# Optimization experiments

Measured on AMD Instinct MI355X. Metric: run time of the kernel, lower is better.

The kernel has to match this reference:

```python
"""Hybrid bidirectional encoder trunk: DEPTH layers, each a macaron pair of half-step SwiGLU FFNs around a parallel-branch token mixer.

Per layer l:
  h = x + 0.5 * SwiGLU_a(RMSNorm(x))
  u = RMSNorm(h)
  [q | k | v | p | g_a | g_b] = u @ W_in                  (single combined input projection)
  y_a = WindowedGQA(rope_partial(q), rope_partial(k), v, sink) @ W_branch_attn   (|i-j| <= 128, banded blocks)
  y_b = MultiScalePool(p) @ W_branch_pool                 (centred windows 2/4/8/16, mean - self)
  h = h + (sigmoid(g_a) * y_a + sigmoid(g_b) * y_b) @ W_out
  x = h + 0.5 * SwiGLU_b(RMSNorm(h))
out = RMSNorm_final(x)

Inputs: x (BATCH, SEQ, D_MODEL) float32 plus per-layer weights stacked on a leading DEPTH axis.
Output: (BATCH, SEQ, D_MODEL).
"""
import jax, jax.numpy as jnp
from jax import lax
import numpy as np

D_MODEL = 1024
BATCH = 4
SEQ = 8192
DEPTH = 2

N_HEADS = 8
N_KV_HEADS = 2
HEAD_DIM = 64
GQA_GROUP = N_HEADS // N_KV_HEADS
ATTN_WIDTH = N_HEADS * HEAD_DIM
KV_WIDTH = N_KV_HEADS * HEAD_DIM
WINDOW = 128
BLOCK = 128
ROPE_THETA = 500000.0
ROT_DIM = HEAD_DIM // 4
POOL_SIZES = (2, 4, 8, 16)
POOL_WIDTH = D_MODEL // 2
POOL_GROUP = POOL_WIDTH // len(POOL_SIZES)
N_BRANCHES = 2
IN_WIDTH = ATTN_WIDTH + 2 * KV_WIDTH + POOL_WIDTH + N_BRANCHES * D_MODEL
D_FF = 2816
EPS = 1e-6


def rms_norm(x, g):
    x32 = x.astype(jnp.float32)
    y = x32 * lax.rsqrt(jnp.mean(x32 * x32, axis=-1, keepdims=True) + EPS)
    return (y * g.astype(jnp.float32)).astype(x.dtype)


def swiglu(u, w1, w3, w2):
    return (jax.nn.silu(u @ w1) * (u @ w3)) @ w2


def rope_tables(s):
    inv_freq = 1.0 / (ROPE_THETA ** (jnp.arange(0, ROT_DIM, 2, dtype=jnp.float32) / ROT_DIM))
    ang = jnp.arange(s, dtype=jnp.float32)[:, None] * inv_freq[None, :]
    return jnp.cos(ang), jnp.sin(ang)


def partial_rope(t, cos, sin):
    half = ROT_DIM // 2
    t32 = t.astype(jnp.float32)
    t1 = t32[..., :half]
    t2 = t32[..., half:ROT_DIM]
    c = cos[None, :, None, :]
    s = sin[None, :, None, :]
    rot = jnp.concatenate([t1 * c - t2 * s, t2 * c + t1 * s, t32[..., ROT_DIM:]], axis=-1)
    return rot.astype(t.dtype)


def banded_blocks(t):
    b, s = t.shape[0], t.shape[1]
    nb = s // BLOCK
    tp = jnp.pad(t, ((0, 0), (BLOCK, BLOCK), (0, 0), (0, 0)))
    parts = [tp[:, i * BLOCK:i * BLOCK + s].reshape(b, nb, BLOCK, t.shape[2], t.shape[3]) for i in range(3)]
    return jnp.concatenate(parts, axis=2)


def windowed_gqa(q, k, v, sink):
    b, s = q.shape[0], q.shape[1]
    nb = s // BLOCK
    qb = q.reshape(b, nb, BLOCK, N_KV_HEADS, GQA_GROUP, HEAD_DIM)
    kb = banded_blocks(k)
    vb = banded_blocks(v)
    scores = jnp.einsum('bnqhgd,bnkhd->bhgnqk', qb, kb).astype(jnp.float32) * (HEAD_DIM ** -0.5)
    blk = jnp.arange(nb)[:, None, None]
    qpos = blk * BLOCK + jnp.arange(BLOCK)[None, :, None]
    kpos = blk * BLOCK - BLOCK + jnp.arange(3 * BLOCK)[None, None, :]
    valid = (jnp.abs(qpos - kpos) <= WINDOW) & (kpos >= 0) & (kpos < s)
    scores = jnp.where(valid, scores, -1e30)
    sink_logit = jnp.broadcast_to(
        sink.astype(jnp.float32).reshape(1, N_KV_HEADS, GQA_GROUP, 1, 1, 1), scores.shape[:-1] + (1,))
    probs = jax.nn.softmax(jnp.concatenate([scores, sink_logit], axis=-1), axis=-1)[..., :-1]
    out = jnp.einsum('bhgnqk,bnkhd->bnqhgd', probs.astype(v.dtype), vb)
    return out.reshape(b, s, ATTN_WIDTH)


def multiscale_pool(p, pool_w, pool_scale):
    b, s, _ = p.shape
    p32 = p.astype(jnp.float32)
    cs = jnp.concatenate([jnp.zeros((b, 1, POOL_WIDTH), jnp.float32), jnp.cumsum(p32, axis=1)], axis=1)
    t = jnp.arange(s)
    outs = []
    for gi, w in enumerate(POOL_SIZES):
        sl = slice(gi * POOL_GROUP, (gi + 1) * POOL_GROUP)
        lo = jnp.clip(t - w // 2, 0, s)
        hi = jnp.clip(t + w // 2, 0, s)
        cnt = (hi - lo).astype(jnp.float32)[None, :, None]
        csg = cs[..., sl]
        mean = (jnp.take(csg, hi, axis=1) - jnp.take(csg, lo, axis=1)) / cnt
        outs.append(mean - p32[..., sl])
    pooled = jnp.stack(outs, axis=2).astype(p.dtype)
    mixed = jnp.einsum('bsgc,gcd->bsgd', pooled, pool_w).reshape(b, s, POOL_WIDTH)
    return mixed * pool_scale


def token_mixer(u, w_in, b_gate, attn_sink, pool_w, pool_scale, w_br_attn, w_br_pool, w_out, cos, sin):
    b, s, _ = u.shape
    proj = u @ w_in
    splits = np.cumsum([ATTN_WIDTH, KV_WIDTH, KV_WIDTH, POOL_WIDTH, D_MODEL]).tolist()
    q, k, v, p, ga, gb = jnp.split(proj, splits, axis=-1)
    q = partial_rope(q.reshape(b, s, N_HEADS, HEAD_DIM), cos, sin)
    k = partial_rope(k.reshape(b, s, N_KV_HEADS, HEAD_DIM), cos, sin)
    v = v.reshape(b, s, N_KV_HEADS, HEAD_DIM)
    y_attn = windowed_gqa(q, k, v, attn_sink) @ w_br_attn
    y_pool = multiscale_pool(p, pool_w, pool_scale) @ w_br_pool
    gate_a = jax.nn.sigmoid(ga + b_gate[:D_MODEL])
    gate_b = jax.nn.sigmoid(gb + b_gate[D_MODEL:])
    return (gate_a * y_attn + gate_b * y_pool) @ w_out


def _w(key, shape, fan_in):
    return jax.random.normal(key, shape, jnp.float32) * (fan_in ** -0.5)


def _gain(key, shape):
    return 1.0 + 0.05 * jax.random.normal(key, shape, jnp.float32)


def setup_inputs(seed: int = 0) -> dict:
    key = jax.random.key(seed)
    ks = jax.random.split(key, 22)
    L = DEPTH
    return {
        "x": jax.random.normal(ks[0], (BATCH, SEQ, D_MODEL), jnp.float32),
        "ffn1_norm": _gain(ks[1], (L, D_MODEL)),
        "ffn1_w1": _w(ks[2], (L, D_MODEL, D_FF), D_MODEL),
        "ffn1_w3": _w(ks[3], (L, D_MODEL, D_FF), D_MODEL),
        "ffn1_w2": _w(ks[4], (L, D_FF, D_MODEL), D_FF),
        "mix_norm": _gain(ks[5], (L, D_MODEL)),
        "w_in": _w(ks[6], (L, D_MODEL, IN_WIDTH), D_MODEL),
        "b_gate": 0.02 * jax.random.normal(ks[7], (L, N_BRANCHES * D_MODEL), jnp.float32),
        "attn_sink": 0.5 * jax.random.normal(ks[8], (L, N_HEADS), jnp.float32),
        "pool_w": _w(ks[9], (L, len(POOL_SIZES), POOL_GROUP, POOL_GROUP), POOL_GROUP),
        "pool_scale": _gain(ks[10], (L, POOL_WIDTH)),
        "w_branch_attn": _w(ks[11], (L, ATTN_WIDTH, D_MODEL), ATTN_WIDTH),
        "w_branch_pool": _w(ks[12], (L, POOL_WIDTH, D_MODEL), POOL_WIDTH),
        "w_out": _w(ks[13], (L, D_MODEL, D_MODEL), D_MODEL),
        "ffn2_norm": _gain(ks[14], (L, D_MODEL)),
        "ffn2_w1": _w(ks[15], (L, D_MODEL, D_FF), D_MODEL),
        "ffn2_w3": _w(ks[16], (L, D_MODEL, D_FF), D_MODEL),
        "ffn2_w2": _w(ks[17], (L, D_FF, D_MODEL), D_FF),
        "final_norm": _gain(ks[18], (D_MODEL,)),
    }


def reference(x, ffn1_norm, ffn1_w1, ffn1_w3, ffn1_w2, mix_norm, w_in, b_gate, attn_sink, pool_w,
              pool_scale, w_branch_attn, w_branch_pool, w_out, ffn2_norm, ffn2_w1, ffn2_w3, ffn2_w2,
              final_norm):
    cos, sin = rope_tables(x.shape[1])
    h = x
    for l in range(DEPTH):
        h = h + 0.5 * swiglu(rms_norm(h, ffn1_norm[l]), ffn1_w1[l], ffn1_w3[l], ffn1_w2[l])
        h = h + token_mixer(rms_norm(h, mix_norm[l]), w_in[l], b_gate[l], attn_sink[l], pool_w[l],
                            pool_scale[l], w_branch_attn[l], w_branch_pool[l], w_out[l], cos, sin)
        h = h + 0.5 * swiglu(rms_norm(h, ffn2_norm[l]), ffn2_w1[l], ffn2_w3[l], ffn2_w2[l])
    return rms_norm(h, final_norm)
```

## Files before the change

kernel.hip:

```cpp
#include <hip/hip_runtime.h>
#include <hip/hip_cooperative_groups.h>
#include <cstdio>
#include <cstdint>
namespace cg = cooperative_groups;
namespace pg8 {
#define PG8_LAS __attribute__((address_space(3)))
typedef unsigned short bf16_t;
typedef short bf16x8 __attribute__((ext_vector_type(8)));
typedef float f32x4 __attribute__((ext_vector_type(4)));
typedef unsigned u32x4 __attribute__((ext_vector_type(4)));
constexpr int BM = 256, BK = 64, HALF = 128, HTB = HALF * BK * 2  , STAGE_BYTES = 8 * HTB, NXCD = 8, WGM = 8;

__host__ __device__ __forceinline__ int lds_byte(int r, int c) { const int st = (r >> 4) * 2 + (c >> 5), rr = r & 15, cc = c & 31, ob = rr * 64 + cc * 2; return st * 1024 + (ob ^ (((ob >> 9) & 1) << 5)); }
__host__ __device__ __forceinline__ void stage_rc(int b, int& R, int& C) { const int st = b / 1024, sb = b % 1024, swz = sb ^ (((sb >> 9) & 1) << 5); R = (st >> 1) * 16 + swz / 64; C = (st & 1) * 32 + (swz % 64) / 2; }
__host__ __device__ __forceinline__ int perm32(int rho) { const int n = rho >> 4, i = rho & 15; return 8 * (i >> 2) + 4 * n + (i & 3); }

struct Unit { int pm, pn; };
struct Gemm { const bf16_t* A; const bf16_t* Bt; int M, N, K; size_t a_gap = 0; };

struct StaticOrder {
    int nM, nN, nwg, G, c;
    __host__ __device__ void init(int M, int N, int G_, int c_) { nM = M / BM; nN = N / BM; nwg = nM * nN; G = G_; c = c_; }
    __host__ __device__ bool next(int i, Unit& u) const {
        const long L = (long)i * G + c; if (L >= nwg) return false;
// ... 171 lines not shown
                        o[0] += bf_lo(zw.x); o[1] += bf_hi(zw.x); o[2] += bf_lo(zw.y); o[3] += bf_hi(zw.y);
                        o[4] += bf_lo(zw.z); o[5] += bf_hi(zw.z); o[6] += bf_lo(zw.w); o[7] += bf_hi(zw.w);
                    }
                    u32x4 w; w.x = cvt_pk_bf16(o[0], o[1]); w.y = cvt_pk_bf16(o[2], o[3]); w.z = cvt_pk_bf16(o[4], o[5]); w.w = cvt_pk_bf16(o[6], o[7]);
                    *(PG8_GAS u32x4*)zp = w;
                }
                if (m == 3) asm volatile("" ::: "memory");
            }
    }
};
template <class Epi, class Sched, bool ALIGN_EPI = false, bool SP2 = false>
__device__ __forceinline__ void gemm_phase(PG8_LAS unsigned char* lds, const Gemm g, const Sched& S, const Epi& E) {
    int tid_ = threadIdx.x; asm volatile("" : "+v"(tid_)); const int tid = tid_, wid = __builtin_amdgcn_readfirstlane(tid >> 6), lane = tid & 63, wr = wid >> 2, wc = wid & 3, fr = lane & 15, fq = lane >> 4;
    const int K = g.K, nt = K / BK;
    unsigned voffA[2], voffB[2];
#pragma unroll
    for (int i = 0; i < 2; ++i) { int R, C; stage_rc(tid * 16 + i * 8192, R, C); const int Rb = Epi::PERM ? ((R & ~31) + perm32(R & 31)) : R;
        voffA[i] = (unsigned)(R * K + C) * 2u; voffB[i] = (unsigned)(Rb * K + C) * 2u; }
    const size_t kstep = (size_t)(BK * 2);
    const size_t hstep = (size_t)HALF * K * 2;
    const size_t tstep = 2 * hstep;
    const unsigned ldsw = (unsigned)wid * 1024u;
    const int aoff = lds_byte(wr * 64 + fr, fq * 8), boff = lds_byte(wc * 32 + fr, fq * 8);
#define PG8_SA(b, h) (((b) * 2 + (h)) * HTB)
#define PG8_SB(b, h) ((4 + (b) * 2 + (h)) * HTB)
#define PG8_STAGE(bufoff, gbase, voff) do { _Pragma("unroll") for (int _i = 0; _i < 2; ++_i) \
        __builtin_amdgcn_global_load_lds((const unsigned*)((const char*)(gbase) + (voff)[_i]), (PG8_LAS unsigned*)(lds + (bufoff) + ldsw + _i * 8192), 16, 0, 0); } while (0)
#define PG8_LDA(dst, b, h) do { _Pragma("unroll") for (int m = 0; m < 4; ++m) _Pragma("unroll") for (int k = 0; k < 2; ++k) dst[m][k] = *(const PG8_LAS bf16x8*)(lds + PG8_SA(b, h) + aoff + m * 2048 + k * 1024); } while (0)
#define PG8_LDB(dst, b, h) do { _Pragma("unroll") for (int n = 0; n < 2; ++n) _Pragma("unroll") for (int k = 0; k < 2; ++k) dst[n][k] = *(const PG8_LAS bf16x8*)(lds + PG8_SB(b, h) + boff + n * 2048 + k * 1024); } while (0)
#define PG8_MMA(ai, bj, At, Bt) do { __builtin_amdgcn_s_setprio(1); _Pragma("unroll") for (int m = 0; m < 4; ++m) _Pragma("unroll") for (int n = 0; n < 2; ++n) _Pragma("unroll") for (int k = 0; k < 2; ++k) \
        acc[ai][bj][m][n] = __builtin_amdgcn_mfma_f32_16x16x32_bf16(Bt[n][k], At[m][k], acc[ai][bj][m][n], 0, 0, 0); __builtin_amdgcn_s_setprio(0); } while (0)
#define PG8_WAIT_V(n) asm volatile("s_waitcnt vmcnt(" #n ")" ::: "memory")
#define PG8_WAIT_L(n) asm volatile("s_waitcnt lgkmcnt(" #n ")" ::: "memory")
#define PG8_BAR __builtin_amdgcn_s_barrier()
#define PG8_SCHED __builtin_amdgcn_sched_barrier(0)
    Unit cur, nxt; int ui = 0;
    if (!S.next(0, cur)) return;
    f32x4 acc[2][2][4][2];
#pragma unroll
    for (int a = 0; a < 2; ++a)
#pragma unroll
        for (int b = 0; b < 2; ++b)
#pragma unroll
            for (int m = 0; m < 4; ++m)
#pragma unroll
                for (int n = 0; n < 2; ++n) acc[a][b][m][n] = (f32x4){0.f, 0.f, 0.f, 0.f};
    bf16x8 At[4][2], B0[2][2], B1[2][2];
    const char* cA = (const char*)g.A + (size_t)cur.pm * tstep + (size_t)(cur.pm >> 4) * g.a_gap; const char* cB = (const char*)g.Bt + (size_t)cur.pn * tstep;
    S.a_ready(cur);
    if constexpr (SP2) {
        PG8_STAGE(PG8_SB(0, 0), cB, voffB); PG8_STAGE(PG8_SB(0, 1), cB + hstep, voffB); PG8_STAGE(PG8_SA(0, 0), cA, voffA); PG8_STAGE(PG8_SA(0, 1), cA + hstep, voffA);
        if (wr == 1) PG8_BAR;
        PG8_WAIT_V(2); PG8_BAR;
        PG8_STAGE(PG8_SB(1, 0), cB + kstep, voffB); PG8_STAGE(PG8_SA(1, 0), cA + kstep, voffA); PG8_STAGE(PG8_SB(1, 1), cB + hstep + kstep, voffB);
        PG8_WAIT_V(6); PG8_BAR;
    } else {
        PG8_STAGE(PG8_SB(0, 0), cB, voffB); PG8_STAGE(PG8_SA(0, 0), cA, voffA); PG8_STAGE(PG8_SB(0, 1), cB + hstep, voffB); PG8_STAGE(PG8_SA(0, 1), cA + hstep, voffA);
        if (wr == 1) PG8_BAR;
        PG8_WAIT_V(4); PG8_BAR;
        PG8_STAGE(PG8_SB(1, 0), cB + kstep, voffB); PG8_STAGE(PG8_SA(1, 0), cA + kstep, voffA); PG8_STAGE(PG8_SB(1, 1), cB + hstep + kstep, voffB);
        PG8_WAIT_V(6); PG8_BAR;
    }
    for (;;) {
        const bool has_next = S.next(ui + 1, nxt);
        const char* nA = has_next ? (const char*)g.A + (size_t)nxt.pm * tstep + (size_t)(nxt.pm >> 4) * g.a_gap : cA; const char* nB = has_next ? (const char*)g.Bt + (size_t)nxt.pn * tstep : cB;
        for (int t = 0; t < nt; t += 2) {
            const bool last = (t == nt - 2);
            const char* a1 = cA + (size_t)(t + 1) * kstep;
            const char* a2 = last ? nA : cA + (size_t)(t + 2) * kstep; const char* b2 = last ? nB : cB + (size_t)(t + 2) * kstep;
            const char* a3 = a2 + kstep; const char* b3 = b2 + kstep;
            if (last && has_next) S.a_ready(nxt);
            if constexpr (SP2) {
            PG8_LDB(B0, 0, 0); PG8_LDB(B1, 0, 1); PG8_SCHED; PG8_LDA(At, 0, 0); PG8_STAGE(PG8_SA(1, 1), a1 + hstep, voffA);
            PG8_WAIT_V(8); PG8_WAIT_L(0); PG8_BAR; PG8_MMA(0, 0, At, B0); PG8_MMA(0, 1, At, B1); PG8_BAR; PG8_SCHED;
            PG8_LDA(At, 0, 1); PG8_STAGE(PG8_SB(0, 0), b2, voffB); PG8_STAGE(PG8_SB(0, 1), b2 + hstep, voffB); PG8_STAGE(PG8_SA(0, 0), a2, voffA);
            PG8_WAIT_V(8); PG8_WAIT_L(0); PG8_BAR; PG8_MMA(1, 0, At, B0); PG8_MMA(1, 1, At, B1); PG8_BAR; PG8_SCHED;
            PG8_LDB(B0, 1, 0); PG8_LDB(B1, 1, 1); PG8_SCHED; PG8_LDA(At, 1, 0); PG8_STAGE(PG8_SA(0, 1), a2 + hstep, voffA);
            PG8_WAIT_V(8); PG8_WAIT_L(0); PG8_BAR; PG8_MMA(0, 0, At, B0); PG8_MMA(0, 1, At, B1); PG8_BAR; PG8_SCHED;
            PG8_LDA(At, 1, 1); PG8_STAGE(PG8_SB(1, 0), b3, voffB); PG8_STAGE(PG8_SB(1, 1), b3 + hstep, voffB); PG8_STAGE(PG8_SA(1, 0), a3, voffA);
            PG8_WAIT_V(8); PG8_WAIT_L(0); PG8_BAR; PG8_MMA(1, 0, At, B0); PG8_MMA(1, 1, At, B1); PG8_BAR; PG8_SCHED;
            } else {
            PG8_LDB(B0, 0, 0); PG8_SCHED; PG8_LDA(At, 0, 0); PG8_STAGE(PG8_SA(1, 1), a1 + hstep, voffA);
            PG8_WAIT_L(8); PG8_BAR; PG8_WAIT_L(0); PG8_MMA(0, 0, At, B0); PG8_BAR; PG8_SCHED;
            PG8_LDB(B1, 0, 1); PG8_STAGE(PG8_SB(0, 0), b2, voffB);
            PG8_BAR; PG8_WAIT_L(0); PG8_MMA(0, 1, At, B1); PG8_BAR;
            PG8_LDA(At, 0, 1); PG8_STAGE(PG8_SA(0, 0), a2, voffA);
            PG8_BAR; PG8_WAIT_L(0); PG8_MMA(1, 0, At, B0); PG8_BAR; PG8_SCHED;
            PG8_STAGE(PG8_SB(0, 1), b2 + hstep, voffB);
            PG8_WAIT_V(6); PG8_BAR; PG8_MMA(1, 1, At, B1); PG8_BAR;
            PG8_LDB(B0, 1, 0); PG8_SCHED; PG8_LDA(At, 1, 0); PG8_STAGE(PG8_SA(0, 1), a2 + hstep, voffA);
            PG8_WAIT_L(8); PG8_BAR; PG8_WAIT_L(0); PG8_MMA(0, 0, At, B0); PG8_BAR; PG8_SCHED;
            PG8_LDB(B1, 1, 1); PG8_STAGE(PG8_SB(1, 0), b3, voffB);
            PG8_BAR; PG8_WAIT_L(0); PG8_MMA(0, 1, At, B1); PG8_BAR;
            PG8_LDA(At, 1, 1); PG8_STAGE(PG8_SA(1, 0), a3, voffA);
            PG8_BAR; PG8_WAIT_L(0); PG8_MMA(1, 0, At, B0); PG8_BAR; PG8_SCHED;
            PG8_STAGE(PG8_SB(1, 1), b3 + hstep, voffB);
            PG8_WAIT_V(6); PG8_BAR; PG8_MMA(1, 1, At, B1); PG8_BAR;
            }
        }
        if constexpr (ALIGN_EPI) { if (wr == 0) PG8_BAR; }
        if constexpr (!Epi::AFTER_DRAIN) { E(acc, cur, wr, wc, fr, fq); S.done(cur); }
        if (!has_next) break;
#pragma unroll
        for (int a = 0; a < 2; ++a)
#pragma unroll
            for (int b = 0; b < 2; ++b)
#pragma unroll
                for (int m = 0; m < 4; ++m)
#pragma unroll
                    for (int n = 0; n < 2; ++n) acc[a][b][m][n] = (f32x4){0.f, 0.f, 0.f, 0.f};
        cur = nxt; cA = nA; cB = nB; ++ui;
        if constexpr (ALIGN_EPI) { if (wr == 1) PG8_BAR; }
    }
    PG8_WAIT_V(0);
    if constexpr (!ALIGN_EPI) { if (wr == 0) PG8_BAR; }
    PG8_BAR;
    if constexpr (Epi::AFTER_DRAIN) { E.fused(acc, cur, wr, wc, fr, fq, lds, wid, lane); S.done(cur); }
#undef PG8_SA
#undef PG8_SB
#undef PG8_STAGE
#undef PG8_LDA
#undef PG8_LDB
#undef PG8_MMA
#undef PG8_WAIT_V
#undef PG8_WAIT_L
#undef PG8_BAR
#undef PG8_SCHED
}
}
#define GAS __attribute__((address_space(1)))
#define LAS __attribute__((address_space(3)))
typedef unsigned short bf16;
typedef unsigned u32x4 __attribute__((ext_vector_type(4)));
typedef unsigned u32x2 __attribute__((ext_vector_type(2)));
typedef float f32x4 __attribute__((ext_vector_type(4)));
typedef short bf16x8 __attribute__((ext_vector_type(8)));
constexpr int NWAVES = 8, NTHR = 512;
constexpr int BATCH = 4, SEQ = 8192, D = 1024, M = BATCH * SEQ, FF = 2816, NUP = 2 * FF, INW = 3328, DEPTH = 2;
constexpr int C_Q = 0, C_K = 512, C_V = 640, C_P = 768, C_GA = 1280, C_GB = 2304;
constexpr int LDS_BYTES = 147456;
constexpr size_t MiB = 1u << 20;
constexpr size_t WS_CTL = 0;
constexpr size_t WS_TAB = 1 * MiB;
constexpr size_t WS_BIAS = 1 * MiB + 512 * 1024;
constexpr size_t WS_SSQ = 2 * MiB;
constexpr size_t WS_W = 4 * MiB;
constexpr size_t W_UP = (size_t)NUP * D * 2, W_DN = (size_t)D * FF * 2, W_IN = (size_t)INW * D * 2, W_BR = (size_t)D * 512 * 2, W_OUT = (size_t)D * D * 2;
constexpr size_t LW_UP1 = 0, LW_DN1 = LW_UP1 + W_UP, LW_IN = LW_DN1 + W_DN, LW_BA = LW_IN + W_IN, LW_BP = LW_BA + W_BR, LW_OUT = LW_BP + W_BR, LW_UP2 = LW_OUT + W_OUT, LW_DN2 = LW_UP2 + W_UP, LW = LW_DN2 + W_DN;
static_assert(LW % 256 == 0 && WS_W + 2 * LW <= 100 * MiB, "weights");
constexpr size_t WS_HB = 100 * MiB;
constexpr size_t OUT_AO = 0, OUT_PL = 32 * MiB;
constexpr size_t WS_R1 = 164 * MiB;
constexpr size_t WS_Z = 372 * MiB;
constexpr size_t WS_END = 436 * MiB;
static_assert(WS_R1 + (size_t)M * INW * 2 <= WS_Z, "ws map");
constexpr size_t G_GAP = (size_t)4096 * (INW - FF) * 2;

__device__ __forceinline__ unsigned f2bf(float f) { unsigned u = __builtin_bit_cast(unsigned, f); return (u + 0x7fffu + ((u >> 16) & 1u)) >> 16; }
__device__ __forceinline__ unsigned pk2(float lo, float hi) { return f2bf(lo) | (f2bf(hi) << 16); }
__device__ __forceinline__ float bflo(unsigned w) { return __uint_as_float(w << 16); }
__device__ __forceinline__ float bfhi(unsigned w) { return __uint_as_float(w & 0xffff0000u); }
__device__ __forceinline__ void unpack8(const u32x4 w, float (&x)[8]) { x[0] = bflo(w.x); x[1] = bfhi(w.x); x[2] = bflo(w.y); x[3] = bfhi(w.y); x[4] = bflo(w.z); x[5] = bfhi(w.z); x[6] = bflo(w.w); x[7] = bfhi(w.w); }
__device__ __forceinline__ u32x4 pack8(const float (&x)[8]) { u32x4 w; w.x = pk2(x[0], x[1]); w.y = pk2(x[2], x[3]); w.z = pk2(x[4], x[5]); w.w = pk2(x[6], x[7]); return w; }
__device__ __forceinline__ float wave_sum(float v) {
#pragma unroll
    for (int o = 1; o < 64; o <<= 1) v += __shfl_xor(v, o);
    return v;
}
#define LDS_WAIT() asm volatile("s_waitcnt lgkmcnt(0)" ::: "memory")

__device__ __forceinline__ void transpose_item(const float* W, int K, int N, bf16* WT, const float* gk, int il, LAS float* scr, int item, int lane) {
    const int nblk = N / 32, kb = item / nblk, nb = item % nblk, k0 = 64 * kb, n0 = 32 * nb;
    const GAS float* Wg = (const GAS float*)W + (size_t)k0 * N + n0 + (lane & 31); const GAS float* gg = (const GAS float*)gk + k0;
    float v[32];
#pragma unroll
    for (int i = 0; i < 32; ++i) v[i] = Wg[(size_t)(2 * i + (lane >> 5)) * N];
    if (gk) {
#pragma unroll
        for (int i = 0; i < 32; ++i) v[i] *= gg[2 * i + (lane >> 5)];
    }
#pragma unroll
    for (int i = 0; i < 32; ++i) scr[(2 * i + (lane >> 5)) * 33 + (lane & 31)] = v[i];
    LDS_WAIT(); asm volatile("" ::: "memory");
    const int c = lane & 7;
#pragma unroll
    for (int j = 0; j < 4; ++j) { const int n = (lane >> 3) + 8 * j; const LAS float* s = scr + (8 * c) * 33 + n;
        u32x4 o; o.x = pk2(s[0 * 33], s[1 * 33]); o.y = pk2(s[2 * 33], s[3 * 33]); o.z = pk2(s[4 * 33], s[5 * 33]); o.w = pk2(s[6 * 33], s[7 * 33]);
        const int nn = n0 + n, drow = il < 0 ? nn : 256 * (nn >> 7) + (nn & 127) + il;
        *(GAS u32x4*)(WT + (size_t)drow * K + k0 + 8 * c) = o; }
    LDS_WAIT(); asm volatile("" ::: "memory");
}
struct Args { const float* in[19]; float* out; unsigned char* ws; int lo, hi; };
__device__ __forceinline__ void prep_phase(const Args& P, LAS unsigned char* lds, int gw, int NGW, int lane, int gtid, int NT, int parts) {
    LAS float* scr = (LAS float*)(lds + (threadIdx.x >> 6) * 16384);
    constexpr int I_UP = (D / 64) * (FF / 32), I_DN = (FF / 64) * (D / 32), I_IN = (D / 64) * (INW / 32), I_BA = (512 / 64) * (D / 32), I_OUT = (D / 64) * (D / 32);
    constexpr int I_LAYER = 4 * I_UP + 2 * I_DN + I_IN + I_BA + I_OUT;
    if (parts & 1) for (int it = gw; it < DEPTH * I_LAYER; it += NGW) {
        const int l = it / I_LAYER; int r = it % I_LAYER;
        unsigned char* wl = P.ws + WS_W + (size_t)l * LW;
        if (r < I_UP) { transpose_item(P.in[2] + (size_t)l * D * FF, D, FF, (bf16*)(wl + LW_UP1), P.in[1] + l * D, 0, scr, r, lane); continue; } r -= I_UP;
        if (r < I_UP) { transpose_item(P.in[3] + (size_t)l * D * FF, D, FF, (bf16*)(wl + LW_UP1), P.in[1] + l * D, 128, scr, r, lane); continue; } r -= I_UP;
        if (r < I_DN) { transpose_item(P.in[4] + (size_t)l * FF * D, FF, D, (bf16*)(wl + LW_DN1), nullptr, -1, scr, r, lane); continue; } r -= I_DN;
        if (r < I_IN) { transpose_item(P.in[6] + (size_t)l * D * INW, D, INW, (bf16*)(wl + LW_IN), P.in[5] + l * D, -1, scr, r, lane); continue; } r -= I_IN;
        if (r < I_BA) { transpose_item(P.in[11] + (size_t)l * 512 * D, 512, D, (bf16*)(wl + LW_BA), nullptr, -1, scr, r, lane); continue; } r -= I_BA;
        if (r < I_OUT) { transpose_item(P.in[13] + (size_t)l * D * D, D, D, (bf16*)(wl + LW_OUT), nullptr, -1, scr, r, lane); continue; } r -= I_OUT;
        if (r < I_UP) { transpose_item(P.in[15] + (size_t)l * D * FF, D, FF, (bf16*)(wl + LW_UP2), P.in[14] + l * D, 0, scr, r, lane); continue; } r -= I_UP;
        if (r < I_UP) { transpose_item(P.in[16] + (size_t)l * D * FF, D, FF, (bf16*)(wl + LW_UP2), P.in[14] + l * D, 128, scr, r, lane); continue; } r -= I_UP;
        transpose_item(P.in[17] + (size_t)l * FF * D, FF, D, (bf16*)(wl + LW_DN2), nullptr, -1, scr, r, lane);
    }
    if (parts & 2) for (int it = gw; it < DEPTH * 64 * 16; it += NGW) {
        const int l = __builtin_amdgcn_readfirstlane(it >> 10), co = __builtin_amdgcn_readfirstlane((it >> 4) & 63), n = (it & 15) * 64 + lane, c0 = co * 8, g = c0 >> 7;
        const GAS float* pw = (const GAS float*)P.in[9] + ((size_t)l * 512 + c0) * 128 + 2 * lane;
        const GAS float* sc = (const GAS float*)P.in[10] + l * 512 + g * 128 + 2 * lane;
        const GAS float* wb = (const GAS float*)P.in[12] + ((size_t)l * 512 + g * 128) * D + n;
        const float s0 = sc[0], s1 = sc[1];
        float pws[8][2];
#pragma unroll
        for (int j = 0; j < 8; ++j) { pws[j][0] = pw[j * 128] * s0; pws[j][1] = pw[j * 128 + 1] * s1; }
        float acc[8];
#pragma unroll
        for (int j = 0; j < 8; ++j) acc[j] = 0.f;
#pragma unroll
        for (int d = 0; d < 128; ++d) {
            const float w = wb[(size_t)d * D];
#pragma unroll
            for (int j = 0; j < 8; ++j) acc[j] += __uint_as_float(__builtin_amdgcn_readlane(__float_as_uint(pws[j][d & 1]), d >> 1)) * w;
        }
        *(GAS u32x4*)((bf16*)(P.ws + WS_W + (size_t)l * LW + LW_BP) + (size_t)n * 512 + c0) = pack8(acc);
    }
    if (parts & 4) for (int idx = gtid; idx < DEPTH * INW; idx += NT) { const int l = idx / INW, c = idx % INW; ((float*)(P.ws + WS_BIAS))[idx] = c >= C_GA ? P.in[7][l * 2 * D + c - C_GA] : 0.f; }
    if (parts & 4) for (int idx = gtid; idx < SEQ * 8; idx += NT) {
        const int pos = idx >> 3, i = idx & 7;
        const float pf = (float)pow(500000.0, (double)(2 * i) / 16.0);
        const float inv = 1.0f / pf;
        const float ang = (float)pos * inv;
        const double x = (double)ang;
        const double kd = rint(x * 0.63661977236758134308);
        const double r = fma(-kd, 6.123233995736766035868820147292e-17, fma(-kd, 1.5707963267948965580, x));
        const double r2 = r * r;
        double sp = 1.0 / 6227020800.0; sp = sp * r2 * -1.0 + 1.0 / 39916800.0; sp = -sp * r2 + 1.0 / 362880.0; sp = -sp * r2 + 1.0 / 5040.0; sp = -sp * r2 + 1.0 / 120.0; sp = -sp * r2 + 1.0 / 6.0; sp = -sp * r2 + 1.0;
        const double sr = sp * r;
        double cp = 1.0 / 479001600.0; cp = -cp * r2 + 1.0 / 3628800.0; cp = -cp * r2 + 1.0 / 40320.0; cp = -cp * r2 + 1.0 / 720.0; cp = -cp * r2 + 1.0 / 24.0; cp = -cp * r2 + 0.5; cp = -cp * r2 + 1.0;
        const int q = ((int)kd) & 3;
        const double cs = (q == 0) ? cp : (q == 1) ? -sr : (q == 2) ? -cp : sr;
        const double sn = (q == 0) ? sr : (q == 1) ? cp : (q == 2) ? -sr : -cp;
        float* tab = (float*)(P.ws + WS_TAB);
        tab[pos * 16 + i] = (float)cs; tab[pos * 16 + 8 + i] = (float)sn;
    }
    if (parts & 8) for (int m = gw; m < M; m += 2 * NGW) {
        f32x4 v[2][4]; float s[2];
#pragma unroll
        for (int r = 0; r < 2; ++r) { const GAS f32x4* xr = (const GAS f32x4*)(P.in[0] + (size_t)(m + r * NGW) * D) + lane;
#pragma unroll
            for (int j = 0; j < 4; ++j) v[r][j] = xr[64 * j]; }
#pragma unroll
        for (int r = 0; r < 2; ++r) { float q = 0.f;
#pragma unroll
            for (int j = 0; j < 4; ++j) q += (v[r][j][0] * v[r][j][0] + v[r][j][1] * v[r][j][1]) + (v[r][j][2] * v[r][j][2] + v[r][j][3] * v[r][j][3]);
            s[r] = wave_sum(q); }
#pragma unroll
        for (int r = 0; r < 2; ++r) { const int mm = m + r * NGW; GAS u32x2* o8 = (GAS u32x2*)(P.ws + WS_HB + (size_t)mm * D * 2) + lane;
#pragma unroll
            for (int j = 0; j < 4; ++j) { u32x2 w; w.x = pk2(v[r][j][0], v[r][j][1]); w.y = pk2(v[r][j][2], v[r][j][3]); o8[64 * j] = w; }
            if (lane < 16) ((GAS float*)(P.ws + WS_SSQ))[(size_t)mm * 16 + lane] = lane == 0 ? s[r] : 0.f; }
    }
}

constexpr int KP = 144, VP = 784, OFF_V = 384 * KP;
static_assert(OFF_V + 64 * VP <= 131072, "attention LDS");
__device__ __forceinline__ bf16x8 as_bf16x8(u32x4 w) { return __builtin_bit_cast(bf16x8, w); }
__device__ __forceinline__ u32x4 pack_p(const f32x4 a, const f32x4 b) {
    u32x4 p;
    asm volatile("v_cvt_pk_bf16_f32 %0, %4, %5\n\tv_cvt_pk_bf16_f32 %1, %6, %7\n\tv_cvt_pk_bf16_f32 %2, %8, %9\n\tv_cvt_pk_bf16_f32 %3, %10, %11\n\ts_nop 1"
                 : "=&v"(p.x), "=&v"(p.y), "=&v"(p.z), "=&v"(p.w)
                 : "v"(a[0]), "v"(a[1]), "v"(a[2]), "v"(a[3]), "v"(b[0]), "v"(b[1]), "v"(b[2]), "v"(b[3]));
    return p;
}
__device__ __forceinline__ void attn_phase(LAS unsigned char* lds, const bf16* PROJ, bf16* AO, const float* tab, const float* sink, int G, int c0, bool own) {
    int tid_ = threadIdx.x; asm volatile("" : "+v"(tid_));
    const int tid = tid_, wid = __builtin_amdgcn_readfirstlane(tid >> 6), lane = tid & 63, fr = lane & 15, fq = lane >> 4;
    const float SC = 0.125f * 1.4426950408889634f, L2E = 1.4426950408889634f;
    const int u_first = own ? ((((c0 & 7) * 32 + (c0 >> 3)) << 1)) : c0, u_step = own ? 1 : G, u_end = own ? u_first + 2 : BATCH * 64 * 2;
    for (int u = u_first; u < u_end; u += u_step) {
        const int kvh = u & 1, blk = (u >> 1) & 63, b = u >> 7;
        const int h = kvh * 4 + (wid >> 1);
        const bf16* qbase = PROJ + ((size_t)b * SEQ + blk * 128 + (wid & 1) * 64 + fr) * INW + C_Q + h * 64 + 8 * fq;
        u32x4 qn0 = *(const GAS u32x4*)qbase, qn1 = *(const GAS u32x4*)(qbase + 32);
        __syncthreads();
#pragma unroll
        for (int it = 0; it < 6; ++it) {
            const int p = it * NTHR + tid, row = p >> 3, pc = p & 7;
            const int kpos = blk * 128 - 128 + row;
            const bool ok = (kpos >= 0) && (kpos < SEQ);
            const int kp = ok ? kpos : 0;
            const bf16* src = PROJ + (size_t)(b * SEQ + kp) * INW + C_K + kvh * 64 + pc * 8;
            u32x4 kw = *(const GAS u32x4*)src;
            if (!ok) kw = (u32x4){0u, 0u, 0u, 0u};
            float x[8], y[8]; unpack8(kw, x);
#pragma unroll
            for (int j = 0; j < 8; ++j) y[j] = __shfl_xor(x[j], 1);
            if (pc < 2) {
                const GAS f32x4* tp = (const GAS f32x4*)(tab + kp * 16);
                const f32x4 ca = tp[0], cb = tp[1], sa = tp[2], sb = tp[3];
                const float sg = pc == 0 ? -1.f : 1.f;
#pragma unroll
                for (int j = 0; j < 4; ++j) { x[j] = x[j] * ca[j] + sg * y[j] * sa[j]; x[4 + j] = x[4 + j] * cb[j] + sg * y[4 + j] * sb[j]; }
                kw = pack8(x);
// ... 94 lines not shown
    }
    __syncthreads();
}
__device__ __forceinline__ void pool_run(const bf16* PROJ, bf16* PL, int m0, int T, int lane) {
    const int h = 1 << (lane >> 4), t0 = m0 & (SEQ - 1);
    const bf16* base = PROJ + (size_t)(m0 - t0) * INW + C_P + lane * 8;
    bf16* outp = PL + (size_t)m0 * 512 + lane * 8;
    float s[8];
#pragma unroll
    for (int k = 0; k < 8; ++k) s[k] = 0.f;
#pragma unroll
    for (int j = 0; j < 16; ++j) {
        const int r = t0 - h + j; const bool ok = (j < 2 * h) && (r >= 0) && (r < SEQ);
        u32x4 w = *(const GAS u32x4*)(base + (size_t)(ok ? r : t0) * INW);
        if (!ok) w = (u32x4){0u, 0u, 0u, 0u};
        float x[8]; unpack8(w, x);
#pragma unroll
        for (int k = 0; k < 8; ++k) s[k] += x[k];
    }
    for (int i0 = 0; i0 < T; i0 += 4) {
        u32x4 ws[4], wa[4], wr[4];
#pragma unroll
        for (int i = 0; i < 4; ++i) {
            const int t = t0 + i0 + i, ra = t + h, rr = t - h;
            ws[i] = *(const GAS u32x4*)(base + (size_t)t * INW);
            wa[i] = *(const GAS u32x4*)(base + (size_t)(ra < SEQ ? ra : t) * INW); if (ra >= SEQ) wa[i] = (u32x4){0u, 0u, 0u, 0u};
            wr[i] = *(const GAS u32x4*)(base + (size_t)(rr >= 0 ? rr : t) * INW); if (rr < 0) wr[i] = (u32x4){0u, 0u, 0u, 0u};
        }
#pragma unroll
        for (int i = 0; i < 4; ++i) {
            const int t = t0 + i0 + i;
            const int lo = (t - h) > 0 ? (t - h) : 0, hi = (t + h) < SEQ ? (t + h) : SEQ;
            const float ic = 1.0f / (float)(hi - lo);
            float x[8], o[8]; unpack8(ws[i], x);
#pragma unroll
            for (int k = 0; k < 8; ++k) o[k] = s[k] * ic - x[k];
            *(GAS u32x4*)(outp + (size_t)(i0 + i) * 512) = pack8(o);
            float xa[8], xr[8]; unpack8(wa[i], xa); unpack8(wr[i], xr);
#pragma unroll
            for (int k = 0; k < 8; ++k) s[k] += xa[k] - xr[k];
        }
    }
}
__device__ __forceinline__ void final_phase(float* out, const bf16* hb, const float* ssq, const float* gfin, int gw, int NGW, int lane, int m_end) {
    const GAS f32x4* gr = (const GAS f32x4*)gfin + 2 * lane;
    const f32x4 g0 = gr[0], g1 = gr[1], g2 = gr[128], g3 = gr[129];
    for (int m = gw; m < m_end; m += 2 * NGW) {
        f32x4 p[2]; u32x4 hv[2][2];
#pragma unroll
        for (int r = 0; r < 2; ++r) { const int mm = m + r * NGW;
            const GAS f32x4* sp = (const GAS f32x4*)(ssq + (size_t)mm * 16) + (lane & 3);
            p[r] = sp[0];
            const GAS u32x4* hr = (const GAS u32x4*)(hb + (size_t)mm * D) + lane; hv[r][0] = hr[0]; hv[r][1] = hr[64]; }
#pragma unroll
        for (int r = 0; r < 2; ++r) { const int mm = m + r * NGW;
            float q = (p[r][0] + p[r][1]) + (p[r][2] + p[r][3]); q += __shfl_xor(q, 1); q += __shfl_xor(q, 2);
            const float rs = rsqrtf(q * (1.0f / D) + 1e-6f);
            GAS f32x4* xr = (GAS f32x4*)(out + (size_t)mm * D) + 2 * lane;
            float x[8]; unpack8(hv[r][0], x);
            xr[0] = (f32x4){x[0], x[1], x[2], x[3]} * rs * g0; xr[1] = (f32x4){x[4], x[5], x[6], x[7]} * rs * g1;
            unpack8(hv[r][1], x);
            xr[128] = (f32x4){x[0], x[1], x[2], x[3]} * rs * g2; xr[129] = (f32x4){x[4], x[5], x[6], x[7]} * rs * g3; }
    }
}

#define RLX_AGENT __ATOMIC_RELAXED, __HIP_MEMORY_SCOPE_AGENT
#define XB_TMO      128
#define XB_XCNT(j)  (256  + 64 * (j))
#define XB_XSUB(j)  (1280 + 64 * (j))
#define XB_XGEN(j)  (2304 + 64 * (j))
#define XB_TOP      3328
#define XB_TOPGEN   3392
#define XCD_BAR_WORDS 3456
#define XB_SPIN_CAP (1u << 18)

__device__ __forceinline__ unsigned xb_ld(unsigned* p)              { return __hip_atomic_load(p, __ATOMIC_RELAXED, __HIP_MEMORY_SCOPE_AGENT); }
__device__ __forceinline__ unsigned xb_add(unsigned* p, unsigned v) { return __hip_atomic_fetch_add(p, v, __ATOMIC_RELAXED, __HIP_MEMORY_SCOPE_AGENT); }
__device__ __forceinline__ unsigned xb_xcc_id() { return (unsigned)__builtin_amdgcn_s_getreg((3 << 11) | 20) & 0xFu; }
#define XB_SPIN(cond, bar) do { unsigned _sp = 0; while (cond) { __builtin_amdgcn_s_sleep(1); \
    if ((++_sp & 255u) == 0u) { if (xb_ld(&(bar)[XB_TMO])) break; if (_sp > XB_SPIN_CAP) { atomicAdd(&(bar)[XB_TMO], 1u); break; } } } } while (0)

struct XcdBarrier {
    unsigned* bar; unsigned x;
    volatile LAS unsigned* st;
};

__device__ __forceinline__ XcdBarrier xcd_barrier_post(unsigned* bar, volatile LAS unsigned* st) {
    XcdBarrier b; b.bar = bar; b.x = xb_xcc_id(); b.st = st;
    if (threadIdx.x == 0) (void)xb_add(&bar[XB_XCNT(b.x)], 1u);
    return b;
}
__device__ __forceinline__ void xcd_barrier_complete(unsigned* bar, unsigned x, unsigned& nloc, unsigned& nx) {
    const unsigned G = gridDim.x * gridDim.y * gridDim.z;
    unsigned sum, cnt, mine, sp = 0u;
    for (;;) {
        sum = 0u; cnt = 0u; mine = 0u;
#pragma unroll
        for (unsigned j = 0; j < 16; ++j) { const unsigned c = xb_ld(&bar[XB_XCNT(j)]); sum += c; cnt += (c > 0u) ? 1u : 0u; mine = (j == x) ? c : mine; }
        if (sum == G) break;
        __builtin_amdgcn_s_sleep(1);
        if ((++sp & 255u) == 0u) { if (xb_ld(&bar[XB_TMO])) break; if (sp > XB_SPIN_CAP) { atomicAdd(&bar[XB_TMO], 1u); break; } }
    }
    nloc = mine > 0u ? mine : 1u; nx = cnt > 0u ? cnt : 1u;
}

__device__ __forceinline__ void xcd_barrier(const XcdBarrier& b) {
    asm volatile("s_waitcnt vmcnt(0)" ::: "memory");
    __syncthreads();
    if (threadIdx.x == 0) {
        unsigned* bar = b.bar;
        __builtin_amdgcn_s_waitcnt(0);
        unsigned nloc = b.st[0], nx = b.st[1];
        if (nloc == 0u) { xcd_barrier_complete(bar, b.x, nloc, nx); b.st[0] = nloc; b.st[1] = nx; }
        const unsigned old = xb_add(&bar[XB_XSUB(b.x)], 1u);
        const unsigned gen = old / nloc;
        if (old + 1u == (gen + 1u) * nloc) {
            __builtin_amdgcn_fence(__ATOMIC_RELEASE, "agent");
            asm volatile("s_waitcnt vmcnt(0)" ::: "memory");
            const unsigned og = xb_add(&bar[XB_TOP], 1u);
            const unsigned tg = og / nx;
            if (og + 1u == (tg + 1u) * nx) xb_add(&bar[XB_TOPGEN], 1u);
            else XB_SPIN(xb_ld(&bar[XB_TOPGEN]) == tg, bar);
            __builtin_amdgcn_fence(__ATOMIC_ACQUIRE, "agent");
            xb_add(&bar[XB_XGEN(b.x)], 1u);
            asm volatile("s_waitcnt vmcnt(0)" ::: "memory");
        } else {
            XB_SPIN(xb_ld(&bar[XB_XGEN(b.x)]) == gen, bar);
            __builtin_amdgcn_fence(__ATOMIC_ACQUIRE, "agent");
            asm volatile("s_waitcnt vmcnt(0)" ::: "memory");
        }
    }
    __syncthreads();
}

#define XB_LSUB(j)  (3456 + 64 * (j))
#define XB_LGEN(j)  (4480 + 64 * (j))
#define XB_TAB      5504
__device__ __forceinline__ void xcd_local_barrier(const XcdBarrier& b) {
    asm volatile("s_waitcnt vmcnt(0)" ::: "memory");
    __syncthreads();
    if (threadIdx.x == 0) {
        unsigned* bar = b.bar;
        __builtin_amdgcn_s_waitcnt(0);
        const unsigned nloc = b.st[0];
        const unsigned old = xb_add(&bar[XB_LSUB(b.x)], 1u);
        const unsigned gen = old / nloc;
        if (old + 1u == (gen + 1u) * nloc) xb_add(&bar[XB_LGEN(b.x)], 1u);
        else XB_SPIN(xb_ld(&bar[XB_LGEN(b.x)]) == gen, bar);
        __builtin_amdgcn_fence(__ATOMIC_ACQUIRE, "agent");
        asm volatile("s_waitcnt vmcnt(0)" ::: "memory");
    }
    __syncthreads();
}
constexpr int RS_OFF = 131072 + 1024, GB_OFF = RS_OFF + 4096;
static_assert(GB_OFF + 8192 <= LDS_BYTES, "spare LDS");
template <class Sched> __device__ __forceinline__ void rstd_setup(LAS unsigned char* lds, const float* ssq, const Sched& S) {
    LAS float* tab = (LAS float*)(lds + RS_OFF);
    int tid = threadIdx.x; asm volatile("" : "+v"(tid));
    int prev = -1; pg8::Unit u;
    for (int i = 0; S.next(i, u); ++i) {
        if (u.pm == prev) continue;
        prev = u.pm;
        const GAS f32x4* sp = (const GAS f32x4*)(ssq + (size_t)(u.pm * 256 + (tid >> 1)) * 16) + (tid & 1) * 2;
        const f32x4 p = sp[0] + sp[1];
        float q = (p[0] + p[1]) + (p[2] + p[3]); q += __shfl_xor(q, 1);
        if (!(tid & 1)) tab[((u.pm >> 3) & 3) * 256 + (tid >> 1)] = rsqrtf(q * (1.0f / D) + 1e-6f);
    }
    __syncthreads();
}

#ifndef MK_N_LAUNCHES
#define MK_N_LAUNCHES 1
#endif
#ifndef REP_PREP
#define REP_PREP 1
#endif
#ifndef REP_PREP_PARTS
#define REP_PREP_PARTS 15
#endif
#ifndef REP_UP
#define REP_UP 1
#endif
#ifndef REP_IN
#define REP_IN 1
#endif
#ifndef REP_ATT
#define REP_ATT 1
#endif
#ifndef REP_DOWN
#define REP_DOWN 1
#endif
#ifndef REP_OUT
#define REP_OUT 1
#endif
#ifndef REP_UPNULL
#define REP_UPNULL 0
#endif
#ifndef REP_BR
#define REP_BR 1
#endif
constexpr int NPH = 2 + 8 * DEPTH;
__global__ void __launch_bounds__(NTHR, 2) mk_fwd(Args a) {
    extern __shared__ __attribute__((aligned(16))) unsigned char lds_raw[];
    LAS unsigned char* lds = (LAS unsigned char*)lds_raw;
    cg::grid_group grid = cg::this_grid();
    const int tid = threadIdx.x, lane = tid & 63, wave = __builtin_amdgcn_readfirstlane(tid >> 6);
    const int G = gridDim.x, bx = blockIdx.x;
    const int gw = bx * NWAVES + wave, NGW = G * NWAVES, gtid = bx * NTHR + tid, NT = G * NTHR;
    unsigned char* ws = a.ws;
    volatile LAS unsigned* MISC = (volatile LAS unsigned*)(lds + 131072 + 320);
    if (tid < 32) MISC[tid] = 0u;
    __syncthreads();
    XcdBarrier bar = xcd_barrier_post((unsigned*)(ws + WS_CTL) + 1024, MISC + 8);
    if (tid == 0) __hip_atomic_store(&bar.bar[XB_TAB + bx], bar.x + 1u, __ATOMIC_RELAXED, __HIP_MEMORY_SCOPE_AGENT);
    if (a.lo < 0) grid.sync();
    int ph = 0;
#define PH_ON (ph >= a.lo && ph < a.hi)
#define PH_END do { if (PH_ON && ph + 1 < a.hi) xcd_barrier(bar); ++ph; } while (0)

    if (PH_ON) for (int rep = 0; rep < REP_PREP; ++rep) { if (rep) xcd_barrier(bar); prep_phase(a, lds, gw, NGW, lane, gtid, NT, rep ? REP_PREP_PARTS : 15); }
    PH_END;
    bool local_ok;
    {
        if (tid == 0) MISC[16] = 1u;
        __syncthreads();
        bool okc = true;
        if (tid < G && tid < NTHR) { const unsigned v = xb_ld(&bar.bar[XB_TAB + tid]), w = xb_ld(&bar.bar[XB_TAB + (tid & 7)]); okc = (v == w) && (v != 0u);
            if (tid < 8) { for (int u2 = 0; u2 < 8; ++u2) if (u2 != tid && xb_ld(&bar.bar[XB_TAB + u2]) == v) okc = false; } }
        if (!okc) MISC[16] = 0u;
        __syncthreads();
        local_ok = (MISC[16] != 0u) && (G == 256) && (MISC[8] == 32u) && (a.hi - a.lo == NPH);
    }
#define PH_END_L(loc) do { if (PH_ON && ph + 1 < a.hi) { if (local_ok && (loc)) xcd_local_barrier(bar); else xcd_barrier(bar); } ++ph; } while (0)
#pragma unroll 1
    for (int l = 0; l < DEPTH; ++l) {
        unsigned char* wsl = a.ws; asm volatile("" : "+s"(wsl));
        unsigned char* wl = wsl + WS_W + (size_t)l * LW;
        float* ssq = (float*)(wsl + WS_SSQ);
        bf16* HB = (bf16*)(wsl + WS_HB); bf16* AO = (bf16*)((unsigned char*)a.out + OUT_AO); bf16* PL = (bf16*)((unsigned char*)a.out + OUT_PL);
        bf16* R1 = (bf16*)(wsl + WS_R1); bf16* Z = (bf16*)(wsl + WS_Z);
        const float* tab = (const float*)(wsl + WS_TAB);
#pragma unroll 1
        for (int f = 0; f < 2; ++f) {
            if (PH_ON) for (int rep = 0; rep < REP_UP; ++rep) {   if (rep) xcd_barrier(bar);
                pg8::Gemm g{HB, (const bf16*)(wl + (f ? LW_UP2 : LW_UP1)), M, NUP, D}; pg8::StaticOrder S; S.init(M, NUP, G, bx);
                rstd_setup(lds, ssq, S);
                pg8::EpiUp E{R1, (const LAS float*)(lds + RS_OFF), FF, G_GAP / 2};
                pg8::gemm_phase<pg8::EpiUp, pg8::StaticOrder, true, true>(lds, g, S, E);
            }
            if (PH_ON) for (int rep = 0; rep < REP_UPNULL; ++rep) {   xcd_barrier(bar);
                pg8::Gemm g{HB, (const bf16*)(wl + (f ? LW_UP2 : LW_UP1)), M, NUP, D}; pg8::StaticOrder S; S.init(M, NUP, G, bx);
                pg8::EpiNull E{(float*)(ws + WS_CTL + 32768)};
                pg8::gemm_phase<pg8::EpiNull, pg8::StaticOrder, true, true>(lds, g, S, E);
            }
            PH_END_L(true);
            if (PH_ON) for (int rep = 0; rep < REP_DOWN; ++rep) {   if (rep) xcd_barrier(bar);
                pg8::Gemm g{R1, (const bf16*)(wl + (f ? LW_DN2 : LW_DN1)), M, D, FF, G_GAP}; pg8::StaticOrder S; S.init(M, D, G, bx);
                pg8::EpiRes E{(l == 0 && f == 0 && rep == 0) ? a.in[0] : nullptr, HB, ssq, rep ? 0.f : 0.5f};
                pg8::gemm_phase<pg8::EpiRes, pg8::StaticOrder, true, true>(lds, g, S, E);
            }
            PH_END_L(!(l == DEPTH - 1 && f == 1));
            if (f == 0) {
                if (PH_ON) for (int rep = 0; rep < REP_IN; ++rep) {   if (rep) xcd_barrier(bar);
                    pg8::Gemm g{HB, (const bf16*)(wl + LW_IN), M, INW, D}; pg8::StaticOrder S; S.init(M, INW, G, bx);
                    { int t_ = threadIdx.x; asm volatile("" : "+v"(t_)); const f32x4 bq = *(const GAS f32x4*)(a.in[7] + l * 2 * D + 4 * t_); *(LAS f32x4*)(lds + GB_OFF + 16 * t_) = bq; }
                    rstd_setup(lds, ssq, S);
                    pg8::EpiIn E{R1, (const LAS float*)(lds + RS_OFF), (const LAS float*)(lds + GB_OFF), INW, C_GA, 0};
                    pg8::gemm_phase<pg8::EpiIn, pg8::StaticOrder, true, true>(lds, g, S, E);
                }
                PH_END;
                if (PH_ON) for (int rep = 0; rep < REP_ATT; ++rep) {   if (rep) xcd_barrier(bar);
                    attn_phase(lds, R1, AO, tab, a.in[8] + l * 8, G, bx, local_ok);
                    {
                        const int run0 = local_ok ? (bx & 7) * 256 + (bx >> 3) * NWAVES + wave : gw, rstep = local_ok ? M : NGW;
                        for (int run = run0; run < M / 16; run += rstep) pool_run(R1, PL, run * 16, 16, lane);
                    }
                }
                PH_END_L(true);
                if (PH_ON) for (int rep = 0; rep < REP_BR; ++rep) {   if (rep) xcd_barrier(bar);
                    { pg8::Gemm g{AO, (const bf16*)(wl + LW_BA), M, D, 512}; pg8::StaticOrder S; S.init(M, D, G, bx);
                      pg8::EpiBr<true> E{R1, Z, INW, C_GA};
                      pg8::gemm_phase<pg8::EpiBr<true>, pg8::StaticOrder, true, true>(lds, g, S, E); }
                    { pg8::Gemm g{PL, (const bf16*)(wl + LW_BP), M, D, 512}; pg8::StaticOrder S; S.init(M, D, G, bx);
                      pg8::EpiBr<false> E{R1, Z, INW, C_GB};
                      pg8::gemm_phase<pg8::EpiBr<false>, pg8::StaticOrder, true, true>(lds, g, S, E); }
                }
                PH_END_L(true);
                if (PH_ON) for (int rep = 0; rep < REP_OUT; ++rep) {   if (rep) xcd_barrier(bar);
                    pg8::Gemm g{Z, (const bf16*)(wl + LW_OUT), M, D, D}; pg8::StaticOrder S; S.init(M, D, G, bx);
                    pg8::EpiRes E{nullptr, HB, ssq, rep ? 0.f : 1.0f};
                    pg8::gemm_phase<pg8::EpiRes, pg8::StaticOrder, true, true>(lds, g, S, E);
                }
                PH_END;
            }
        }
    }
    if (PH_ON) final_phase(a.out, (const bf16*)(ws + WS_HB), (const float*)(ws + WS_SSQ), a.in[18], gw, NGW, lane, M);
    PH_END;
}

extern "C" void kernel_launch(void* const* d_in, const int* in_sizes, int n_in, void* d_out, int out_size, void* d_ws, size_t ws_size, hipStream_t stream) {
    static int grid = 0;
    if (grid == 0) {
        if (n_in != 19 || out_size != M * D || ws_size < WS_END) { fprintf(stderr, "kernel_launch: unexpected shapes (n_in %d, out %d, ws %zu)\n", n_in, out_size, ws_size); grid = -1; return; }
        int dev = 0, cus = 0, per_cu = 0;
        (void)hipGetDevice(&dev); (void)hipDeviceGetAttribute(&cus, hipDeviceAttributeMultiprocessorCount, dev);
        if (hipFuncSetAttribute((const void*)mk_fwd, hipFuncAttributeMaxDynamicSharedMemorySize, LDS_BYTES) != hipSuccess) { fprintf(stderr, "kernel_launch: hipFuncSetAttribute failed\n"); grid = -1; return; }
        if (hipOccupancyMaxActiveBlocksPerMultiprocessor(&per_cu, (const void*)mk_fwd, NTHR, LDS_BYTES) != hipSuccess || per_cu < 1) { fprintf(stderr, "kernel_launch: occupancy query failed (%d)\n", per_cu); per_cu = 1; }
        (void)hipGetLastError();
        grid = cus * 1;
        fprintf(stderr, "kernel_launch: cus %d per_cu %d grid %d\n", cus, per_cu, grid);
    }
    if (grid < 0) return;
    if (hipMemsetAsync((char*)d_ws + WS_CTL, 0, 65536, stream) != hipSuccess) { fprintf(stderr, "kernel_launch: hipMemsetAsync failed\n"); return; }
    Args a{};
    for (int i = 0; i < 19; ++i) a.in[i] = (const float*)d_in[i];
    a.out = (float*)d_out; a.ws = (unsigned char*)d_ws;
#if MK_N_LAUNCHES == 1
    a.lo = 0; a.hi = NPH;
    void* args[] = {&a};
    hipError_t e = hipLaunchCooperativeKernel((const void*)mk_fwd, dim3(grid), dim3(NTHR), args, LDS_BYTES, stream);
    if (e != hipSuccess) fprintf(stderr, "kernel_launch: cooperative launch failed: %s (grid %d)\n", hipGetErrorString(e), grid);
#else
    for (int ph = 0; ph < NPH; ++ph) { a.lo = ph; a.hi = ph + 1; hipLaunchKernelGGL(mk_fwd, dim3(grid), dim3(NTHR), LDS_BYTES, stream, a); }
#endif
}
```

Measured before the change: 3.097 ms.

## Replace grid barriers with XCD-pair and XCD-local barriers, localize final phase

Adds a two-level barrier that synchronises only pairs of XCDs. It uses this after the input projection and the output projection, which previously used full grid barriers. The last FFN barrier now uses an XCD-local barrier, and the final norm phase assigns rows per XCD so the data stays local. AO/PL scratch moves from the output buffer into a new workspace region, so the final phase no longer aliases the buffers it writes. The goal is lower cross-die synchronisation cost, at the risk of correctness if any cross-pair data dependency was missed.

```diff
diff --git a/kernel.hip b/kernel.hip
--- a/kernel.hip
+++ b/kernel.hip
@@ -347,7 +347,8 @@
 constexpr size_t OUT_AO = 0, OUT_PL = 32 * MiB;
 constexpr size_t WS_R1 = 164 * MiB;
 constexpr size_t WS_Z = 372 * MiB;
-constexpr size_t WS_END = 436 * MiB;
+constexpr size_t WS_AOPL = 436 * MiB;
+constexpr size_t WS_END = 500 * MiB;
 static_assert(WS_R1 + (size_t)M * INW * 2 <= WS_Z, "ws map");
 constexpr size_t G_GAP = (size_t)4096 * (INW - FF) * 2;
 
@@ -748,6 +749,37 @@
     }
     __syncthreads();
 }
+#define XB_PSUB(j)     (5760 + 64 * (j))
+#define XB_PGEN(j)     (6784 + 64 * (j))
+#define XB_PTOP(p)     (7808 + 64 * (p))
+#define XB_PTOPGEN(p)  (8064 + 64 * (p))
+__device__ __forceinline__ void xcd_pair_barrier(const XcdBarrier& b, unsigned pair) {
+    asm volatile("s_waitcnt vmcnt(0)" ::: "memory");
+    __syncthreads();
+    if (threadIdx.x == 0) {
+        unsigned* bar = b.bar;
+        __builtin_amdgcn_s_waitcnt(0);
+        const unsigned nloc = b.st[0];
+        const unsigned old = xb_add(&bar[XB_PSUB(b.x)], 1u);
+        const unsigned gen = old / nloc;
+        if (old + 1u == (gen + 1u) * nloc) {
+            __builtin_amdgcn_fence(__ATOMIC_RELEASE, "agent");
+            asm volatile("s_waitcnt vmcnt(0)" ::: "memory");
+            const unsigned og = xb_add(&bar[XB_PTOP(pair)], 1u);
+            const unsigned tg = og / 2u;
+            if (og + 1u == (tg + 1u) * 2u) xb_add(&bar[XB_PTOPGEN(pair)], 1u);
+            else XB_SPIN(xb_ld(&bar[XB_PTOPGEN(pair)]) == tg, bar);
+            __builtin_amdgcn_fence(__ATOMIC_ACQUIRE, "agent");
+            xb_add(&bar[XB_PGEN(b.x)], 1u);
+            asm volatile("s_waitcnt vmcnt(0)" ::: "memory");
+        } else {
+            XB_SPIN(xb_ld(&bar[XB_PGEN(b.x)]) == gen, bar);
+            __builtin_amdgcn_fence(__ATOMIC_ACQUIRE, "agent");
+            asm volatile("s_waitcnt vmcnt(0)" ::: "memory");
+        }
+    }
+    __syncthreads();
+}
 constexpr int RS_OFF = 131072 + 1024, GB_OFF = RS_OFF + 4096;
 static_assert(GB_OFF + 8192 <= LDS_BYTES, "spare LDS");
 template <class Sched> __device__ __forceinline__ void rstd_setup(LAS unsigned char* lds, const float* ssq, const Sched& S) {
@@ -827,13 +859,14 @@
         __syncthreads();
         local_ok = (MISC[16] != 0u) && (G == 256) && (MISC[8] == 32u) && (a.hi - a.lo == NPH);
     }
+#define PH_END_P do { if (PH_ON && ph + 1 < a.hi) { if (local_ok) xcd_pair_barrier(bar, (unsigned)(bx & 7) >> 1); else xcd_barrier(bar); } ++ph; } while (0)
 #define PH_END_L(loc) do { if (PH_ON && ph + 1 < a.hi) { if (local_ok && (loc)) xcd_local_barrier(bar); else xcd_barrier(bar); } ++ph; } while (0)
 #pragma unroll 1
     for (int l = 0; l < DEPTH; ++l) {
         unsigned char* wsl = a.ws; asm volatile("" : "+s"(wsl));
         unsigned char* wl = wsl + WS_W + (size_t)l * LW;
         float* ssq = (float*)(wsl + WS_SSQ);
-        bf16* HB = (bf16*)(wsl + WS_HB); bf16* AO = (bf16*)((unsigned char*)a.out + OUT_AO); bf16* PL = (bf16*)((unsigned char*)a.out + OUT_PL);
+        bf16* HB = (bf16*)(wsl + WS_HB); bf16* AO = (bf16*)(wsl + WS_AOPL); bf16* PL = (bf16*)(wsl + WS_AOPL + 32 * MiB);
         bf16* R1 = (bf16*)(wsl + WS_R1); bf16* Z = (bf16*)(wsl + WS_Z);
         const float* tab = (const float*)(wsl + WS_TAB);
 #pragma unroll 1
@@ -855,7 +888,7 @@
                 pg8::EpiRes E{(l == 0 && f == 0 && rep == 0) ? a.in[0] : nullptr, HB, ssq, rep ? 0.f : 0.5f};
                 pg8::gemm_phase<pg8::EpiRes, pg8::StaticOrder, true, true>(lds, g, S, E);
             }
-            PH_END_L(!(l == DEPTH - 1 && f == 1));
+            PH_END_L(true);
             if (f == 0) {
                 if (PH_ON) for (int rep = 0; rep < REP_IN; ++rep) {   if (rep) xcd_barrier(bar);
                     pg8::Gemm g{HB, (const bf16*)(wl + LW_IN), M, INW, D}; pg8::StaticOrder S; S.init(M, INW, G, bx);
@@ -864,7 +897,7 @@
                     pg8::EpiIn E{R1, (const LAS float*)(lds + RS_OFF), (const LAS float*)(lds + GB_OFF), INW, C_GA, 0};
                     pg8::gemm_phase<pg8::EpiIn, pg8::StaticOrder, true, true>(lds, g, S, E);
                 }
-                PH_END;
+                PH_END_P;
                 if (PH_ON) for (int rep = 0; rep < REP_ATT; ++rep) {   if (rep) xcd_barrier(bar);
                     attn_phase(lds, R1, AO, tab, a.in[8] + l * 8, G, bx, local_ok);
                     {
@@ -887,11 +920,14 @@
                     pg8::EpiRes E{nullptr, HB, ssq, rep ? 0.f : 1.0f};
                     pg8::gemm_phase<pg8::EpiRes, pg8::StaticOrder, true, true>(lds, g, S, E);
                 }
-                PH_END;
-            }
-        }
-    }
-    if (PH_ON) final_phase(a.out, (const bf16*)(ws + WS_HB), (const float*)(ws + WS_SSQ), a.in[18], gw, NGW, lane, M);
+                PH_END_P;
+            }
+        }
+    }
+    if (PH_ON) {
+        const int f0 = local_ok ? (bx & 7) * 4096 + (bx >> 3) * NWAVES + wave : gw, fs = local_ok ? 256 : NGW, fe = local_ok ? (bx & 7) * 4096 + 4096 : M;
+        final_phase(a.out, (const bf16*)(ws + WS_HB), (const float*)(ws + WS_SSQ), a.in[18], f0, fs, lane, fe);
+    }
     PH_END;
 }
 
```

After: 3.052 ms (median of 2 runs). About the same (-1.4%).
